# Kernel tuning notes

Hardware: AMD Instinct MI355X
Metric: run time of the kernel (lower is better)

Reference implementation:

```python
"""Hybrid bidirectional encoder trunk (parallel head groups, Hymba-style) applied to two request groups
with shared weights.

Inputs:
  x_prompt (BATCH, SEQ, D_MODEL), x_sample (DEC_BATCH, DEC_SEQ, D_MODEL)
  meta_tokens (N_META, D_MODEL) prepended to every sequence, dropped from outputs.
Each of DEPTH layers:
  h += 0.5 * SwiGLU1(RMSNorm(h))                                   (macaron half-step)
  u  = RMSNorm(h) @ w_in   -> [q | k | v | conv_B | conv_C | conv_h]
  attention head group: GQA, per-head RMS q/k norm, 2-D axial rotary, bidirectional, 128-query blocks
  conv head group: B * dwconv3_centred(C * h)
  h += concat(per-head RMSNorm(attn), per-group RMSNorm(conv)) @ w_out
  h += 0.5 * SwiGLU2(RMSNorm(h))                                   (macaron half-step)
Final RMSNorm. Outputs: y_prompt (BATCH, SEQ, D_MODEL), y_sample (DEC_BATCH, DEC_SEQ, D_MODEL).
"""
import jax, jax.numpy as jnp
from jax import lax

D_MODEL = 1024
BATCH = 4
SEQ = 4096
DEPTH = 4
DEC_BATCH = 8
DEC_SEQ = 8192

N_META = 16
GRID_W = 64
HEAD_DIM = 64
ATTN_WIDTH = 512
N_Q_HEADS = ATTN_WIDTH // HEAD_DIM
N_KV_HEADS = 2
KV_GROUP = N_Q_HEADS // N_KV_HEADS
KV_WIDTH = N_KV_HEADS * HEAD_DIM
CONV_WIDTH = D_MODEL - ATTN_WIDTH
CONV_GROUPS = CONV_WIDTH // HEAD_DIM
D_FF = 2816
Q_BLOCK = 128
ROPE_THETA = 10000.0
ROPE_PAIRS_AXIS = HEAD_DIM // 4
EPS = 1e-6
IN_WIDTH = ATTN_WIDTH + 2 * KV_WIDTH + 3 * CONV_WIDTH
SPLIT_POINTS = (ATTN_WIDTH,
                ATTN_WIDTH + KV_WIDTH,
                ATTN_WIDTH + 2 * KV_WIDTH,
                ATTN_WIDTH + 2 * KV_WIDTH + CONV_WIDTH,
                ATTN_WIDTH + 2 * KV_WIDTH + 2 * CONV_WIDTH)


def rms_norm(x, g):
    xf = x.astype(jnp.float32)
    y = xf * lax.rsqrt(jnp.mean(xf * xf, axis=-1, keepdims=True) + EPS)
    return (y * g.astype(jnp.float32)).astype(x.dtype)


def group_rms_norm(x, g, n_groups):
    b, l, w = x.shape
    xf = x.astype(jnp.float32).reshape(b, l, n_groups, w // n_groups)
    y = xf * lax.rsqrt(jnp.mean(xf * xf, axis=-1, keepdims=True) + EPS)
    return (y.reshape(b, l, w) * g.astype(jnp.float32)).astype(x.dtype)


def swiglu(x, w_gate, w_up, w_down):
    return (jax.nn.silu(x @ w_gate) * (x @ w_up)) @ w_down


def rope_tables(n_tokens):
    rows = n_tokens // GRID_W
    row = jnp.repeat(jnp.arange(rows, dtype=jnp.float32), GRID_W)
    col = jnp.tile(jnp.arange(GRID_W, dtype=jnp.float32), rows)
    row = jnp.concatenate([jnp.zeros((N_META,), jnp.float32), row])
    col = jnp.concatenate([jnp.zeros((N_META,), jnp.float32), col])
    freqs = ROPE_THETA ** (-jnp.arange(ROPE_PAIRS_AXIS, dtype=jnp.float32) / ROPE_PAIRS_AXIS)
    ang = jnp.concatenate([row[:, None] * freqs, col[:, None] * freqs], axis=-1)
    return jnp.cos(ang), jnp.sin(ang)


def apply_rope(x, cos, sin):
    b, l, h, d = x.shape
    xf = x.astype(jnp.float32).reshape(b, l, h, d // 2, 2)
    x0, x1 = xf[..., 0], xf[..., 1]
    c = cos[None, :, None, :]
    s = sin[None, :, None, :]
    out = jnp.stack([x0 * c - x1 * s, x0 * s + x1 * c], axis=-1)
    return out.reshape(b, l, h, d).astype(x.dtype)


def attend(qb, k, v):
    s = jnp.einsum("bqhgd,bkhd->bhgqk", qb, k, preferred_element_type=jnp.float32)
    p = jax.nn.softmax(s * (HEAD_DIM ** -0.5), axis=-1).astype(v.dtype)
    return jnp.einsum("bhgqk,bkhd->bqhgd", p, v)


def attention_group(a_q, a_k, a_v, q_gain, k_gain, cos, sin):
    b, l, _ = a_q.shape
    q = rms_norm(a_q.reshape(b, l, N_Q_HEADS, HEAD_DIM), q_gain)
    k = rms_norm(a_k.reshape(b, l, N_KV_HEADS, HEAD_DIM), k_gain)
    v = a_v.reshape(b, l, N_KV_HEADS, HEAD_DIM)
    q = apply_rope(q, cos, sin).reshape(b, l, N_KV_HEADS, KV_GROUP, HEAD_DIM)
    k = apply_rope(k, cos, sin)
    o_meta = attend(q[:, :N_META], k, v).reshape(b, N_META, ATTN_WIDTH)
    n = l - N_META
    n_blk = n // Q_BLOCK
    q_blocks = q[:, N_META:].reshape(b, n_blk, Q_BLOCK, N_KV_HEADS, KV_GROUP, HEAD_DIM)
    q_blocks = jnp.moveaxis(q_blocks, 1, 0)
    o = lax.map(lambda qb: attend(qb, k, v), q_blocks)
    o = jnp.moveaxis(o, 0, 1).reshape(b, n, ATTN_WIDTH)
    return jnp.concatenate([o_meta, o], axis=1)


def conv_group(c_b, c_c, c_h, w, bias):
    u = c_c * c_h
    up = jnp.pad(u, ((0, 0), (1, 1), (0, 0)))
    y = up[:, :-2] * w[0] + up[:, 1:-1] * w[1] + up[:, 2:] * w[2] + bias
    return c_b * y


def trunk(x, meta_tokens, ffn1_norm, ffn1_w_gate, ffn1_w_up, ffn1_w_down, mix_norm, w_in,
          q_norm, k_norm, conv_w, conv_b, attn_out_norm, conv_out_norm, w_out,
          ffn2_norm, ffn2_w_gate, ffn2_w_up, ffn2_w_down, final_norm):
    b, n, d = x.shape
    meta = jnp.broadcast_to(meta_tokens[None].astype(x.dtype), (b, N_META, d))
    h = jnp.concatenate([meta, x], axis=1)
    cos, sin = rope_tables(n)
    for l in range(DEPTH):
        h = h + 0.5 * swiglu(rms_norm(h, ffn1_norm[l]), ffn1_w_gate[l], ffn1_w_up[l], ffn1_w_down[l])
        u = rms_norm(h, mix_norm[l]) @ w_in[l]
        a_q, a_k, a_v, c_b, c_c, c_h = jnp.split(u, SPLIT_POINTS, axis=-1)
        y_att = attention_group(a_q, a_k, a_v, q_norm[l], k_norm[l], cos, sin)
        y_conv = conv_group(c_b, c_c, c_h, conv_w[l], conv_b[l])
        y_att = group_rms_norm(y_att, attn_out_norm[l], N_Q_HEADS)
        y_conv = group_rms_norm(y_conv, conv_out_norm[l], CONV_GROUPS)
        h = h + jnp.concatenate([y_att, y_conv], axis=-1) @ w_out[l]
        h = h + 0.5 * swiglu(rms_norm(h, ffn2_norm[l]), ffn2_w_gate[l], ffn2_w_up[l], ffn2_w_down[l])
    return rms_norm(h[:, N_META:], final_norm)


def setup_inputs(seed: int = 0) -> dict:
    key = jax.random.key(seed)
    ks = jax.random.split(key, 24)
    f32 = jnp.float32

    def nrm(k, shape, scale):
        return jax.random.normal(k, shape, f32) * scale

    def gain(k, shape):
        return 1.0 + 0.01 * jax.random.normal(k, shape, f32)

    return {
        "x_prompt": nrm(ks[0], (BATCH, SEQ, D_MODEL), 1.0),
        "x_sample": nrm(ks[1], (DEC_BATCH, DEC_SEQ, D_MODEL), 1.0),
        "meta_tokens": nrm(ks[2], (N_META, D_MODEL), 1.0),
        "ffn1_norm": gain(ks[3], (DEPTH, D_MODEL)),
        "ffn1_w_gate": nrm(ks[4], (DEPTH, D_MODEL, D_FF), D_MODEL ** -0.5),
        "ffn1_w_up": nrm(ks[5], (DEPTH, D_MODEL, D_FF), D_MODEL ** -0.5),
        "ffn1_w_down": nrm(ks[6], (DEPTH, D_FF, D_MODEL), D_FF ** -0.5),
        "mix_norm": gain(ks[7], (DEPTH, D_MODEL)),
        "w_in": nrm(ks[8], (DEPTH, D_MODEL, IN_WIDTH), D_MODEL ** -0.5),
        "q_norm": gain(ks[9], (DEPTH, HEAD_DIM)),
        "k_norm": gain(ks[10], (DEPTH, HEAD_DIM)),
        "conv_w": nrm(ks[11], (DEPTH, 3, CONV_WIDTH), 3 ** -0.5),
        "conv_b": nrm(ks[12], (DEPTH, CONV_WIDTH), 0.01),
        "attn_out_norm": gain(ks[13], (DEPTH, ATTN_WIDTH)),
        "conv_out_norm": gain(ks[14], (DEPTH, CONV_WIDTH)),
        "w_out": nrm(ks[15], (DEPTH, D_MODEL, D_MODEL), D_MODEL ** -0.5),
        "ffn2_norm": gain(ks[16], (DEPTH, D_MODEL)),
        "ffn2_w_gate": nrm(ks[17], (DEPTH, D_MODEL, D_FF), D_MODEL ** -0.5),
        "ffn2_w_up": nrm(ks[18], (DEPTH, D_MODEL, D_FF), D_MODEL ** -0.5),
        "ffn2_w_down": nrm(ks[19], (DEPTH, D_FF, D_MODEL), D_FF ** -0.5),
        "final_norm": gain(ks[20], (D_MODEL,)),
    }


def reference(x_prompt, x_sample, meta_tokens, ffn1_norm, ffn1_w_gate, ffn1_w_up, ffn1_w_down,
              mix_norm, w_in, q_norm, k_norm, conv_w, conv_b, attn_out_norm, conv_out_norm, w_out,
              ffn2_norm, ffn2_w_gate, ffn2_w_up, ffn2_w_down, final_norm):
    y_prompt = trunk(x_prompt, meta_tokens, ffn1_norm, ffn1_w_gate, ffn1_w_up, ffn1_w_down,
                     mix_norm, w_in, q_norm, k_norm, conv_w, conv_b, attn_out_norm, conv_out_norm,
                     w_out, ffn2_norm, ffn2_w_gate, ffn2_w_up, ffn2_w_down, final_norm)
    y_sample = trunk(x_sample, meta_tokens, ffn1_norm, ffn1_w_gate, ffn1_w_up, ffn1_w_down,
                     mix_norm, w_in, q_norm, k_norm, conv_w, conv_b, attn_out_norm, conv_out_norm,
                     w_out, ffn2_norm, ffn2_w_gate, ffn2_w_up, ffn2_w_down, final_norm)
    return (y_prompt, y_sample)
```

## Files before the change

kernel.hip:

```cpp
#include <hip/hip_runtime.h>
#include <hip/hip_cooperative_groups.h>
#include <hip/hip_bf16.h>
#include <cstdio>
#include <cstdint>
#include <cmath>
namespace cg = cooperative_groups;
namespace pg8 {
#define PG8_LAS __attribute__((address_space(3)))
typedef unsigned short bf16_t;
typedef short bf16x8 __attribute__((ext_vector_type(8)));
typedef float f32x4 __attribute__((ext_vector_type(4)));
typedef unsigned u32x4 __attribute__((ext_vector_type(4)));
constexpr int BM = 256, BK = 64, HALF = 128, HTB = HALF * BK * 2  , STAGE_BYTES = 8 * HTB, NXCD = 8, WGM = 8;

__host__ __device__ __forceinline__ int lds_byte(int r, int c) { const int st = (r >> 4) * 2 + (c >> 5), rr = r & 15, cc = c & 31, ob = rr * 64 + cc * 2; return st * 1024 + (ob ^ (((ob >> 9) & 1) << 5)); }
__host__ __device__ __forceinline__ void stage_rc(int b, int& R, int& C) { const int st = b / 1024, sb = b % 1024, swz = sb ^ (((sb >> 9) & 1) << 5); R = (st >> 1) * 16 + swz / 64; C = (st & 1) * 32 + (swz % 64) / 2; }
__host__ __device__ __forceinline__ int perm32(int rho) { const int n = rho >> 4, i = rho & 15; return 8 * (i >> 2) + 4 * n + (i & 3); }

struct Unit { int pm, pn; };
struct Gemm { const bf16_t* A; const bf16_t* Bt; int M, N, K; };

struct StaticOrder {
    int nM, nN, nwg, G, c;
    __host__ __device__ void init(int M, int N, int G_, int c_) { nM = M / BM; nN = N / BM; nwg = nM * nN; G = G_; c = c_; }
// ... 239 lines not shown
#undef PG8_WAIT_V
#undef PG8_WAIT_L
#undef PG8_BAR
#undef PG8_SCHED
}
}

namespace attn_body {
using bf16=__hip_bfloat16;
using bf16x8=__attribute__((ext_vector_type(8)))short;
using s16x4=__attribute__((ext_vector_type(4)))short;
using f32x16=__attribute__((ext_vector_type(16)))float;
using u32x4=__attribute__((ext_vector_type(4)))unsigned;
constexpr int D=64,QP=512,KP=128,OP=1024;
typedef float f32x4 __attribute__((ext_vector_type(4)));
constexpr int NW=8,QBLK=32,QB=QBLK*NW,KVBLK=64;
__device__ __forceinline__ int crow(int r,int hi){return (r&3)+8*(r>>2)+4*hi;}
#define SBAR() __builtin_amdgcn_sched_barrier(0)
#define ATTN_STORE16(p,v) (*(u32x4*)(p)=(v))
__device__ __forceinline__ void mmask(f32x16&p0,f32x16&p1,bool any,bool all){
  const float NEG=-INFINITY;
  #pragma unroll
  for(int r=0;r<16;++r){p1[r]=any?NEG:p1[r]; p0[r]=((r>=8)?any:all)?NEG:p0[r];}
}
constexpr int NSLOT=3, SLOTB=8192;
constexpr int LDS_K=0, LDS_V=NSLOT*SLOTB, LDS_WS=2*NSLOT*SLOTB, LDS_OST=LDS_WS+NW*64*4, LDS_BYTES=LDS_OST+NW*4096;
constexpr float C2=0.125f*1.4426950408889634f;
__device__ __forceinline__ void glds16(const void*gsrc,unsigned lds_dst){unsigned keep;
  asm volatile("s_mov_b32 %0, m0\n\ts_mov_b32 m0, %2\n\ts_nop 0\n\tglobal_load_lds_dwordx4 %1, off\n\ts_mov_b32 m0, %0":"=&s"(keep):"v"(gsrc),"s"(lds_dst):"memory");}
__device__ __forceinline__ float max3f(float a,float b,float c){float r;asm("v_max3_f32 %0, %1, %2, %3":"=v"(r):"v"(a),"v"(b),"v"(c));return r;}
__device__ __forceinline__ float max2f(float a,float b){float r;asm("v_max_f32_e32 %0, %1, %2":"=v"(r):"v"(a),"v"(b));return r;}
__device__ __forceinline__ float fadd_s(float a,float b){float r;asm("v_add_f32_e32 %0, %1, %2":"=v"(r):"v"(a),"v"(b));return r;}
__device__ __forceinline__ float fsub_s(float a,float b){float r;asm("v_sub_f32_e32 %0, %1, %2":"=v"(r):"v"(a),"v"(b));return r;}
typedef float f32x2_t __attribute__((ext_vector_type(2))); typedef __bf16 bf16x2_t __attribute__((ext_vector_type(2)));
__device__ __forceinline__ unsigned cvtpk_s(float lo,float hi){f32x2_t v={lo,hi};bf16x2_t b=__builtin_convertvector(v,bf16x2_t);return __builtin_bit_cast(unsigned,b);}
#define WAIT_BAR(N) asm volatile("s_waitcnt vmcnt(" #N ") lgkmcnt(0)\n\ts_barrier":::"memory")

__device__ __forceinline__ void qkt(f32x16&p0,f32x16&p1,const char*Kslot,const bf16x8*qr,const f32x16&negm,int r32,int hi){
  const char*kb=Kslot+hi*1024+r32*16;
  #pragma unroll
  for(int d0=0;d0<4;++d0){
    const bf16x8 b0=*reinterpret_cast<const bf16x8*>(kb+d0*2048);
    const bf16x8 b1=*reinterpret_cast<const bf16x8*>(kb+d0*2048+512);
    if(d0==0){p0=__builtin_amdgcn_mfma_f32_32x32x16_bf16(b0,qr[0],negm,0,0,0);p1=__builtin_amdgcn_mfma_f32_32x32x16_bf16(b1,qr[0],negm,0,0,0);}
    else{p0=__builtin_amdgcn_mfma_f32_32x32x16_bf16(b0,qr[d0],p0,0,0,0);p1=__builtin_amdgcn_mfma_f32_32x32x16_bf16(b1,qr[d0],p1,0,0,0);}}
}
typedef __attribute__((address_space(3))) const char* lds_cptr;
typedef short v4i16_t __attribute__((ext_vector_type(4)));
__device__ __forceinline__ void kload8(bf16x8*kf,lds_cptr kp){
  kf[0]=*(const __attribute__((address_space(3))) bf16x8*)(kp);      kf[1]=*(const __attribute__((address_space(3))) bf16x8*)(kp+512);
  kf[2]=*(const __attribute__((address_space(3))) bf16x8*)(kp+2048); kf[3]=*(const __attribute__((address_space(3))) bf16x8*)(kp+2560);
  kf[4]=*(const __attribute__((address_space(3))) bf16x8*)(kp+4096); kf[5]=*(const __attribute__((address_space(3))) bf16x8*)(kp+4608);
  kf[6]=*(const __attribute__((address_space(3))) bf16x8*)(kp+6144); kf[7]=*(const __attribute__((address_space(3))) bf16x8*)(kp+6656);
}
__device__ __forceinline__ void kload2(bf16x8*kf,lds_cptr kp,int j){ kf[2*j]=*(const __attribute__((address_space(3))) bf16x8*)(kp+j*2048); kf[2*j+1]=*(const __attribute__((address_space(3))) bf16x8*)(kp+j*2048+512); }
__device__ __forceinline__ s16x4 vtr(lds_cptr p){ return __builtin_bit_cast(s16x4,__builtin_amdgcn_ds_read_tr16_b64_v4i16((__attribute__((address_space(3))) v4i16_t*)p)); }
__device__ __forceinline__ float rowmax(const f32x16&p0,const f32x16&p1){
  float a=max3f(p0[0],p0[1],p1[0]),b=max3f(p0[2],p0[3],p1[1]);a=max3f(a,p1[2],p1[3]);
  #pragma unroll
  for(int r=4;r<16;r+=4){a=max3f(a,p0[r],p0[r+1]);b=max3f(b,p0[r+2],p0[r+3]);a=max3f(a,p1[r],p1[r+1]);b=max3f(b,p1[r+2],p1[r+3]);}
  const float m=max2f(a,b);
  auto rr=__builtin_amdgcn_permlane32_swap(__float_as_uint(m),__float_as_uint(m),false,false);
  return max2f(__uint_as_float(rr[0]),__uint_as_float(rr[1]));
}
__device__ __forceinline__ void pv(f32x16*o,int vb,bf16x8 pa0,bf16x8 pa1,bf16x8 pa2,bf16x8 pa3){
  #pragma unroll
  for(int d0=0;d0<2;++d0){s16x4 lo[4],hi[4];
    #pragma unroll
    for(int ks=0;ks<4;++ks){
      asm volatile("ds_read_b64_tr_b16 %0,%1 offset:%c2":"=&v"(lo[ks]):"v"(vb),"i"(d0*4096+ks*1024):"memory");
      asm volatile("ds_read_b64_tr_b16 %0,%1 offset:%c2":"=&v"(hi[ks]):"v"(vb),"i"(d0*4096+ks*1024+512):"memory");}
    asm volatile("s_waitcnt lgkmcnt(0)":::"memory");SBAR();
    #define PK(k) (bf16x8){lo[k][0],lo[k][1],lo[k][2],lo[k][3],hi[k][0],hi[k][1],hi[k][2],hi[k][3]}
    o[d0]=__builtin_amdgcn_mfma_f32_32x32x16_bf16(pa0,PK(0),o[d0],0,0,0);
    o[d0]=__builtin_amdgcn_mfma_f32_32x32x16_bf16(pa1,PK(1),o[d0],0,0,0);
    o[d0]=__builtin_amdgcn_mfma_f32_32x32x16_bf16(pa2,PK(2),o[d0],0,0,0);
    o[d0]=__builtin_amdgcn_mfma_f32_32x32x16_bf16(pa3,PK(3),o[d0],0,0,0);
    #undef PK
  }
}

template<int THRL> __device__ __forceinline__ void attn_unit(long qrow0,int is_meta,long kvbase,int NR,long metarow,int h,const bf16*Q,const bf16*__restrict__ K,const bf16*__restrict__ V,bf16*O,char*shm){
  int tid_=threadIdx.x; asm volatile("":"+v"(tid_)); const int tid=tid_,lane=tid&63,r32=lane&31,hi=lane>>5; const int wid=__builtin_amdgcn_readfirstlane(tid>>6);
  const long qrow_l=is_meta?(metarow+(long)((wid*QBLK+r32)&63)):(qrow0+wid*QBLK+r32);
  const bf16*Qw=Q+qrow_l*QP+h*D;
  const bf16*Kh=K+(h>>2)*D,*Vh=V+(h>>2)*D;
  const unsigned lds0=(unsigned)(uintptr_t)shm;
  float*wsf=(float*)(shm+LDS_WS)+wid*64;
  const bf16*ksrc=Kh+(long)lane*KP+wid*8;
  const bf16*vsrc=Vh+(long)(16*(wid&3)+(lane>>2))*KP+(wid>>2)*32+(lane&3)*8;
  #define TROW(t) (kvbase+(long)(t)*KVBLK)
  const unsigned kdst=lds0+LDS_K+wid*1024, vdst=lds0+LDS_V+wid*1024;
  #define DMA_K(t,slot) glds16(ksrc+TROW(t)*KP,(unsigned)__builtin_amdgcn_readfirstlane(kdst+(slot)))
  #define DMA_V(t,slot) glds16(vsrc+TROW(t)*KP,(unsigned)__builtin_amdgcn_readfirstlane(vdst+(slot)))
  const int vb0=(int)(lds0+LDS_V)+((lane>>4)&1)*32+(lane&3)*8+(4*hi+((lane&15)>>2))*64;
  const char*Kbase=shm+LDS_K; bf16x8 kf[8];
  const lds_cptr shm3=(lds_cptr)shm; const lds_cptr kp0=shm3+LDS_K+hi*1024+r32*16; const lds_cptr vp0=shm3+LDS_V+((lane>>4)&1)*32+(lane&3)*8+(4*hi+((lane&15)>>2))*64;
  const int NT=NR+2;
  DMA_K(0,0);DMA_V(0,0);DMA_K(1,SLOTB);
  bf16x8 qr[4];
  #pragma unroll
  for(int d0=0;d0<4;++d0)qr[d0]=*reinterpret_cast<const bf16x8*>(&Qw[d0*16+hi*8]);
  float mhat=0.f,l_reg=0.f;f32x16 o[2];o[0]=f32x16{};o[1]=f32x16{};f32x16 negm=f32x16{};asm volatile("":"+v"(negm));
  #define CMASK(P0,P1,t) do{ mmask(P0,P1,(t)>=NT-2,(t)==NT-1); }while(0)
  bool resc=false;
  #define START(P0,P1) do{ const float rm=rowmax(P0,P1); resc=false; \
    { const float dl=rm; mhat=fadd_s(mhat,dl); \
      _Pragma("unroll") for(int r=0;r<16;++r){P0[r]=fsub_s(P0[r],dl);P1[r]=fsub_s(P1[r],dl);} \
      _Pragma("unroll") for(int r=0;r<16;++r)negm[r]=-mhat; asm volatile("":"+v"(negm)); } \
    _Pragma("unroll") for(int r=0;r<16;++r)P0[r]=__builtin_amdgcn_exp2f(P0[r]); }while(0)
  #define RESC() do{ if(resc){ asm volatile("s_waitcnt lgkmcnt(0)":::"memory"); \
      _Pragma("unroll") for(int d_=0;d_<2;++d_) _Pragma("unroll") for(int r=0;r<16;++r)o[d_][r]*=wsf[crow(r,hi)]; } }while(0)
  f32x16 pA0,pA1,pB0,pB1;
  int sl_prev=0,sl_cur=0,sl_next=SLOTB;
  #define ROT() do{sl_prev=sl_cur;sl_cur=sl_next;sl_next=(sl_next==(NSLOT-1)*SLOTB)?0:sl_next+SLOTB;}while(0)
  DMA_K(2,2*SLOTB);
  WAIT_BAR(3);
  qkt(pA0,pA1,Kbase,qr,negm,r32,hi);asm volatile("s_nop 15\n\ts_nop 7":"+v"(pA0),"+v"(pA1));
  START(pA0,pA1);
  _Pragma("unroll") for(int r=0;r<16;++r)pA1[r]=__builtin_amdgcn_exp2f(pA1[r]);
  WAIT_BAR(0);
  DMA_K(3,0);DMA_V(1,SLOTB);
  ROT();
  kload8(kf,kp0+sl_cur);
  WAIT_BAR(2);
  s16x4 vlo[8],vhi[8]; u32x4 pw0,pw1,pw2,pw3;
  #define PKW(P,B) cvtpk_s(P[B],P[B+1])
  #define PAF(k) __builtin_bit_cast(bf16x8,pw##k)
  #define VFR(i) (bf16x8){vlo[i][0],vlo[i][1],vlo[i][2],vlo[i][3],vhi[i][0],vhi[i][1],vhi[i][2],vhi[i][3]}
  #define PIN(x) asm volatile("":"+v"(x))
  #define MX3(a,b,c) __builtin_fmaxf(__builtin_fmaxf((a),(b)),(c))
  #define GAPA(MF,A0,A1,A2,A3,W0,W1,PW) do{ MF; sacc+=A0; sacc+=A1; sacc+=A2; sacc+=A3; PIN(sacc); W0; W1; PIN(PW); SBAR(); }while(0)
  #define EX(v) __builtin_amdgcn_exp2f(v)
  #define GAPB(MF,X,B) do{ MF; X[B]=EX(X[B]); X[B+1]=EX(X[B+1]); X[B+2]=EX(X[B+2]); X[B+3]=EX(X[B+3]); PIN(X); SBAR(); }while(0)
  #define VRD(i) do{ vlo[i]=vtr(vp_+(((i)>>2)*4096+((i)&3)*1024)); vhi[i]=vtr(vp_+(((i)>>2)*4096+((i)&3)*1024+512)); }while(0)
  #define KRD(G,j) do{ if(G){ kload2(kf,kp0+sl_next,j); SBAR(); } }while(0)
  #define STEP(C0,C1,P0,P1,t,GK,GV,GL) do{ SBAR(); \
    const lds_cptr vp_=vp0+sl_prev; \
    VRD(0); SBAR(); float sacc=(P0[0]+P0[1]); \
    GAPA(C0=__builtin_amdgcn_mfma_f32_32x32x16_bf16(kf[0],qr[0],negm,0,0,0), P0[2],P0[3],P0[4],P0[5],     pw0[0]=PKW(P0,0), pw0[1]=PKW(P0,2), pw0); \
    VRD(4); SBAR(); GAPA(C1=__builtin_amdgcn_mfma_f32_32x32x16_bf16(kf[1],qr[0],negm,0,0,0), P0[6],P0[7],P0[8],P0[9],     pw0[2]=PKW(P0,4), pw0[3]=PKW(P0,6), pw0); \
    VRD(1); SBAR(); GAPA(C0=__builtin_amdgcn_mfma_f32_32x32x16_bf16(kf[2],qr[1],C0,0,0,0),   P0[10],P0[11],P0[12],P0[13], pw1[0]=PKW(P0,8), pw1[1]=PKW(P0,10), pw1); \
    VRD(5); SBAR(); GAPA(C1=__builtin_amdgcn_mfma_f32_32x32x16_bf16(kf[3],qr[1],C1,0,0,0),   P0[14],P0[15],P1[0],P1[1],   pw1[2]=PKW(P0,12),pw1[3]=PKW(P0,14), pw1); \
    VRD(2); SBAR(); GAPA(C0=__builtin_amdgcn_mfma_f32_32x32x16_bf16(kf[4],qr[2],C0,0,0,0),   P1[2],P1[3],P1[4],P1[5],     pw2[0]=PKW(P1,0), pw2[1]=PKW(P1,2), pw2); \
    VRD(6); SBAR(); GAPA(C1=__builtin_amdgcn_mfma_f32_32x32x16_bf16(kf[5],qr[2],C1,0,0,0),   P1[6],P1[7],P1[8],P1[9],     pw2[2]=PKW(P1,4), pw2[3]=PKW(P1,6), pw2); \
    VRD(3); SBAR(); GAPA(C0=__builtin_amdgcn_mfma_f32_32x32x16_bf16(kf[6],qr[3],C0,0,0,0),   P1[10],P1[11],P1[12],P1[13], pw3[0]=PKW(P1,8), pw3[1]=PKW(P1,10), pw3); \
    VRD(7); SBAR(); GAPA(C1=__builtin_amdgcn_mfma_f32_32x32x16_bf16(kf[7],qr[3],C1,0,0,0),   P1[14],P1[15],0.f,0.f,       pw3[2]=PKW(P1,12),pw3[3]=PKW(P1,14), pw3); \
    l_reg+=sacc; \
    if(GK){DMA_K((t)+3,sl_cur);} if(GV){DMA_V((t)+1,sl_next);} \
    CMASK(C0,C1,t); \
    { float a=MX3(C0[0],C0[1],C1[0]),b=MX3(C0[2],C0[3],C1[1]); a=MX3(a,C1[2],C1[3]); \
      _Pragma("unroll") for(int r=4;r<16;r+=4){a=MX3(a,C0[r],C0[r+1]);b=MX3(b,C0[r+2],C0[r+3]);a=MX3(a,C1[r],C1[r+1]);b=MX3(b,C1[r+2],C1[r+3]);} \
      float rm=__builtin_fmaxf(a,b); { auto rr=__builtin_amdgcn_permlane32_swap(__float_as_uint(rm),__float_as_uint(rm),false,false); rm=__builtin_fmaxf(__uint_as_float(rr[0]),__uint_as_float(rr[1])); } \
      resc=false; \
      if(__builtin_expect(__any(rm>(float)THRL),0)){ const float dl=__builtin_fmaxf(rm,0.f); mhat+=dl; \
        _Pragma("unroll") for(int r=0;r<16;++r){C0[r]-=dl;C1[r]-=dl;} \
        _Pragma("unroll") for(int r=0;r<16;++r)negm[r]=-mhat; asm volatile("":"+v"(negm)); \
        const float f=__builtin_amdgcn_exp2f(-dl); l_reg*=f; if(hi==0)wsf[r32]=f; resc=true; } } \
    SBAR(); \
    GAPB(o[0]=__builtin_amdgcn_mfma_f32_32x32x16_bf16(PAF(0),VFR(0),o[0],0,0,0), C0,0); \
    GAPB(o[1]=__builtin_amdgcn_mfma_f32_32x32x16_bf16(PAF(0),VFR(4),o[1],0,0,0), C0,4); \
    KRD(GL,0); GAPB(o[0]=__builtin_amdgcn_mfma_f32_32x32x16_bf16(PAF(1),VFR(1),o[0],0,0,0), C0,8); \
    KRD(GL,1); GAPB(o[1]=__builtin_amdgcn_mfma_f32_32x32x16_bf16(PAF(1),VFR(5),o[1],0,0,0), C0,12); \
    KRD(GL,2); GAPB(o[0]=__builtin_amdgcn_mfma_f32_32x32x16_bf16(PAF(2),VFR(2),o[0],0,0,0), C1,0); \
    KRD(GL,3); GAPB(o[1]=__builtin_amdgcn_mfma_f32_32x32x16_bf16(PAF(2),VFR(6),o[1],0,0,0), C1,4); \
    GAPB(o[0]=__builtin_amdgcn_mfma_f32_32x32x16_bf16(PAF(3),VFR(3),o[0],0,0,0), C1,8); \
    GAPB(o[1]=__builtin_amdgcn_mfma_f32_32x32x16_bf16(PAF(3),VFR(7),o[1],0,0,0), C1,12); \
    }while(0)
  int t=1;
  #undef CMASK
  #define CMASK(P0,P1,t) do{}while(0)
  for(;t+5<NT;t+=2){
    STEP(pB0,pB1,pA0,pA1,t,true,true,true);     WAIT_BAR(2); RESC(); ROT();
    STEP(pA0,pA1,pB0,pB1,t+1,true,true,true);   WAIT_BAR(2); RESC(); ROT();
  }
  #undef CMASK
  #define CMASK(P0,P1,t) do{ mmask(P0,P1,(t)>=NT-2,(t)==NT-1); }while(0)
  #define ENDW(tt) do{ if((tt)+3<NT){WAIT_BAR(2);} else if((tt)+2<NT){WAIT_BAR(1);} else {WAIT_BAR(0);} }while(0)
  for(;t+1<NT;t+=2){
    STEP(pB0,pB1,pA0,pA1,t,(t+3<NT),(t+1<NT),(t+1<NT));       ENDW(t);   RESC(); ROT();
    STEP(pA0,pA1,pB0,pB1,t+1,(t+4<NT),(t+2<NT),(t+2<NT));     ENDW(t+1); RESC(); ROT();
  }
  STEP(pB0,pB1,pA0,pA1,NT-1,false,false,false); RESC();
  { float sacc=pB0[0]+pB0[1]; _Pragma("unroll") for(int r=2;r<16;++r)sacc+=pB0[r]; _Pragma("unroll") for(int r=0;r<16;++r)sacc+=pB1[r]; l_reg+=sacc;
    pw0=(u32x4){PKW(pB0,0),PKW(pB0,2),PKW(pB0,4),PKW(pB0,6)};pw1=(u32x4){PKW(pB0,8),PKW(pB0,10),PKW(pB0,12),PKW(pB0,14)};pw2=(u32x4){PKW(pB1,0),PKW(pB1,2),PKW(pB1,4),PKW(pB1,6)};pw3=(u32x4){PKW(pB1,8),PKW(pB1,10),PKW(pB1,12),PKW(pB1,14)};
    SBAR(); pv(o,vb0+sl_cur,PAF(0),PAF(1),PAF(2),PAF(3)); }
  #undef PKW
  #undef PAF
  #undef VFR
  #undef PIN
  #undef MX3
  #undef GAPA
  #undef GAPB
  #undef EX
  #undef VRD
  #undef KRD
  #undef STEP
  #undef ENDW
  {auto rr=__builtin_amdgcn_permlane32_swap(__float_as_uint(l_reg),__float_as_uint(l_reg),false,false);l_reg=__uint_as_float(rr[0])+__uint_as_float(rr[1]);}
  if(hi==0)wsf[32+r32]=l_reg;asm volatile("s_waitcnt lgkmcnt(0)":::"memory");
  float rli[16];
  #pragma unroll
  for(int r=0;r<16;++r)rli[r]=__builtin_amdgcn_rcpf(wsf[32+crow(r,hi)]);
  { bf16*stg=(bf16*)(shm+LDS_OST)+wid*2048;
    #pragma unroll
    for(int r=0;r<16;++r){const int orow=crow(r,hi);
      #pragma unroll
      for(int d0=0;d0<2;++d0)stg[orow*64+d0*32+r32]=__float2bfloat16(o[d0][r]*rli[r]);}
    asm volatile("s_waitcnt lgkmcnt(0)":::"memory");
    #pragma unroll
    for(int i=0;i<4;++i){const int row=i*8+(lane>>3),ch=lane&7; const u32x4 w=*(const u32x4*)(stg+row*64+ch*8);
      float x[8];
      #pragma unroll
      for(int e=0;e<4;++e){x[2*e]=__uint_as_float(w[e]<<16); x[2*e+1]=__uint_as_float(w[e]&0xffff0000u);}
      float ss=((x[0]*x[0]+x[1]*x[1])+(x[2]*x[2]+x[3]*x[3]))+((x[4]*x[4]+x[5]*x[5])+(x[6]*x[6]+x[7]*x[7]));
      ss+=__shfl_xor(ss,1); ss+=__shfl_xor(ss,2); ss+=__shfl_xor(ss,4);
      const float rn=rsqrtf(ss*(1.0f/64.0f)+1e-6f);
      u32x4 v; v.x=cvtpk_s(x[0]*rn,x[1]*rn); v.y=cvtpk_s(x[2]*rn,x[3]*rn); v.z=cvtpk_s(x[4]*rn,x[5]*rn); v.w=cvtpk_s(x[6]*rn,x[7]*rn);
      const long orow_g=is_meta?(metarow+row):(qrow0+wid*QBLK+row);
      const bool ok=(!is_meta)||(wid==0&&row<16);
      if(ok) ATTN_STORE16(O+orow_g*OP+h*D+ch*8,v);} }
  asm volatile("s_waitcnt lgkmcnt(0)\n\ts_barrier":::"memory");
  #undef DMA_K
  #undef TROW
  #undef DMA_V
  #undef CMASK
  #undef START
  #undef RESC
  #undef ROT
}
constexpr int ATTN_LDS_BYTES=LDS_BYTES;
#undef SBAR
#undef WAIT_BAR
}

constexpr int NWAVES = 8;
constexpr int DM = 1024, DFF = 2816, NIN = 2304, DEPTH = 4;
constexpr int NREAL = 81920, MB = 81920, MP = 82688;
constexpr int NSEQ = 12;
constexpr size_t MiB = 1u << 20;
constexpr size_t WS_CTL = 0, WS_ROPE = 4096, WS_STATS = 32768, WS_W = 6 * MiB, WS_H = 165 * MiB, WS_BIG = 327 * MiB;
constexpr size_t WS_END = WS_BIG + (size_t)MP * 2816 * 2;
constexpr size_t W_GU = (size_t)2 * DFF * DM, W_D = (size_t)DM * DFF, W_IN = (size_t)NIN * DM, W_OUT = (size_t)DM * DM;
constexpr size_t WL_1GU = 0, WL_1D = WL_1GU + W_GU, WL_IN = WL_1D + W_D, WL_OUT = WL_IN + W_IN, WL_2GU = WL_OUT + W_OUT, WL_2D = WL_2GU + W_GU, WL_SZ = WL_2D + W_D;
static_assert(WS_STATS + (size_t)MP * 16 * 4 <= WS_W && WS_W + WL_SZ * 2 * DEPTH <= WS_H && WS_H + (size_t)MP * DM * 2 <= WS_BIG, "ws map");
constexpr int RING_BYTES = 131072, LDS_BYTES = 147456;
static_assert(attn_body::ATTN_LDS_BYTES <= RING_BYTES, "attention LDS");

#define LAS __attribute__((address_space(3)))
typedef unsigned short bf16;
typedef unsigned v4u __attribute__((ext_vector_type(4)));
typedef float f32x4 __attribute__((ext_vector_type(4)));
__device__ __forceinline__ unsigned f2bf(float f) { unsigned u = __builtin_bit_cast(unsigned, f); return (u + 0x7fffu + ((u >> 16) & 1u)) >> 16; }
__device__ __forceinline__ unsigned pk2(float lo, float hi) { return f2bf(lo) | (f2bf(hi) << 16); }
__device__ __forceinline__ float bflo(unsigned w) { return __builtin_bit_cast(float, w << 16); }
__device__ __forceinline__ float bfhi(unsigned w) { return __builtin_bit_cast(float, w & 0xffff0000u); }
__device__ __forceinline__ float wave_sum(float v) {
#pragma unroll
    for (int o = 1; o < 64; o <<= 1) v += __shfl_xor(v, o);
    return v;
}
__device__ __forceinline__ void tr_item(const float* W, int K, int N, const float* gain, bf16* WT, int drow0, LAS float* scr, int k0, int n0, int lane) {
#pragma unroll 8
    for (int i = 0; i < 32; ++i) { const int kk = 2 * i + (lane >> 5); const float g = gain ? gain[k0 + kk] : 1.0f; scr[kk * 33 + (lane & 31)] = g * W[(size_t)(k0 + kk) * N + n0 + (lane & 31)]; }
    asm volatile("s_waitcnt lgkmcnt(0)" ::: "memory");
    const int c = lane & 7;
#pragma unroll
    for (int j = 0; j < 4; ++j) { const int n = (lane >> 3) + 8 * j; const LAS float* s = scr + (8 * c) * 33 + n;
        v4u o; o.x = pk2(s[0 * 33], s[1 * 33]); o.y = pk2(s[2 * 33], s[3 * 33]); o.z = pk2(s[4 * 33], s[5 * 33]); o.w = pk2(s[6 * 33], s[7 * 33]);
        *(v4u*)(WT + (size_t)(drow0 + n) * K + k0 + 8 * c) = o; }
    asm volatile("s_waitcnt lgkmcnt(0)" ::: "memory");
}
__device__ __forceinline__ int win_drow(int n0) {
    if (n0 < 1280) { const int hd = n0 >> 6, bj = (n0 >> 5) & 1; return 256 * (hd >> 2) + 128 * bj + 32 * (hd & 3); }
    if (n0 < 1792) { const int t = (n0 - 1280) >> 7, w = (n0 - 1280) & 127; return 1280 + 256 * t + w; }
    { const int t = (n0 - 1792) >> 7, w = (n0 - 1792) & 127; return 1280 + 256 * t + 128 + w; }
}
__device__ __forceinline__ long seq_base(int q) { return q < 4 ? 4096L * q : 16384L + 8192L * (q - 4); }

struct Args { const float* in[21]; float* out; unsigned char* ws; };

__global__ void __launch_bounds__(NWAVES * 64, 2) hymba_fwd(Args args) {
    extern __shared__ __attribute__((aligned(16))) unsigned char lds[];
    cg::grid_group grid = cg::this_grid();
    const int tid = threadIdx.x, lane0 = tid & 63, wave = __builtin_amdgcn_readfirstlane(tid >> 6);
    const int G = gridDim.x, bx = blockIdx.x;
    const int gw = bx * NWAVES + wave, NGW = G * NWAVES;
    unsigned char* ws = args.ws;
    unsigned* ctl = (unsigned*)(ws + WS_CTL);
    float* rope = (float*)(ws + WS_ROPE);
    float* stats = (float*)(ws + WS_STATS);
    bf16* Wb = (bf16*)(ws + WS_W);
    bf16* HB = (bf16*)(ws + WS_H);
    bf16* BIG = (bf16*)(ws + WS_BIG);
    bf16* ACT = BIG;
    bf16* Qb = BIG; bf16* Kb = BIG + (size_t)MP * 512; bf16* Vb = BIG + (size_t)MP * 640; bf16* CBb = BIG + (size_t)MP * 768; bf16* Ub = BIG + (size_t)MP * 1280; bf16* Yb = BIG + (size_t)MP * 1792;
    LAS unsigned char* ldsp = (LAS unsigned char*)lds;
    const float* x_prompt = args.in[0]; const float* x_sample = args.in[1]; const float* meta = args.in[2];

    {
        const int lane = lane0;
        if (bx == 0 && tid < 64) ctl[tid] = 0u;
        { const int gt = bx * (NWAVES * 64) + tid;
          if (gt < 2048) { const int pos = gt >> 4, i = gt & 15; const double fr = exp2(-(double)i * (13.287712379549449 / 16.0)); double s, c; sincos((double)pos * fr, &s, &c); rope[2 * gt] = (float)c; rope[2 * gt + 1] = (float)s; } }
        LAS float* scr = (LAS float*)(ldsp + wave * 16384);
        constexpr int I_GU = 16 * 88, I_D = 44 * 32, I_IN = 16 * 72, I_OUT = 16 * 32, I_L = 4 * I_GU + 2 * I_D + I_IN + I_OUT;
        for (int it = gw; it < DEPTH * I_L; it += NGW) {
            const int l = it / I_L; int r = it % I_L; bf16* WL = Wb + (size_t)l * WL_SZ;
            if (r < 4 * I_GU) { const int which = r / I_GU; r %= I_GU; const int kb = r / 88, nb = r % 88, n0 = 32 * nb;
                const float* W = args.in[(which < 2 ? 4 : 17) + (which & 1)] + (size_t)l * DM * DFF; const float* gn = args.in[which < 2 ? 3 : 16] + l * DM;
                tr_item(W, DM, DFF, gn, WL + (which < 2 ? WL_1GU : WL_2GU), 256 * (n0 >> 7) + (n0 & 127) + ((which & 1) ? 128 : 0), scr, 64 * kb, n0, lane); continue; }
            r -= 4 * I_GU;
            if (r < 2 * I_D) { const int which = r / I_D; r %= I_D; const int kb = r / 32, nb = r % 32;
                tr_item(args.in[which ? 19 : 6] + (size_t)l * DFF * DM, DFF, DM, nullptr, WL + (which ? WL_2D : WL_1D), 32 * nb, scr, 64 * kb, 32 * nb, lane); continue; }
            r -= 2 * I_D;
            if (r < I_IN) { const int kb = r / 72, nb = r % 72;
                tr_item(args.in[8] + (size_t)l * DM * NIN, DM, NIN, args.in[7] + l * DM, WL + WL_IN, win_drow(32 * nb), scr, 64 * kb, 32 * nb, lane); continue; }
            r -= I_IN;
            { const int kb = r / 32, nb = r % 32; const int k0 = 64 * kb;
              const float* gn = (k0 < 512) ? (args.in[13] + l * 512 + 0) : (args.in[14] + l * 512 - 512);
              tr_item(args.in[15] + (size_t)l * DM * DM, DM, DM, gn, WL + WL_OUT, 32 * nb, scr, k0, 32 * nb, lane); }
        }
        for (int row = gw; row < MP; row += NGW) {
            const float* src = nullptr;
            if (row < 16384) src = x_prompt + (size_t)row * DM; else if (row < NREAL) src = x_sample + (size_t)(row - 16384) * DM;
            else { const int i = (row - MB) & 63; if (i < 16) src = meta + (size_t)i * DM; }
            f32x4 v[4]; float ss = 0.f;
#pragma unroll
            for (int j = 0; j < 4; ++j) { v[j] = src ? ((const f32x4*)src)[lane + 64 * j] : (f32x4){0.f, 0.f, 0.f, 0.f}; ss += (v[j][0] * v[j][0] + v[j][1] * v[j][1]) + (v[j][2] * v[j][2] + v[j][3] * v[j][3]); }
            ss = wave_sum(ss);
#pragma unroll
            for (int j = 0; j < 4; ++j) {
                ((unsigned long long*)(HB + (size_t)row * DM))[lane + 64 * j] = (unsigned long long)pk2(v[j][0], v[j][1]) | ((unsigned long long)pk2(v[j][2], v[j][3]) << 32); }
            if (lane < 16) stats[(size_t)row * 16 + lane] = (lane == 0) ? ss : 0.f;
        }
    }
    grid.sync();

    for (int l = 0; l < DEPTH; ++l) {
        const bf16* WL = Wb + (size_t)l * WL_SZ;
        for (int s = 0; s < 2; ++s) {
            if (s == 1) {
#ifndef NO_WIN
                { pg8::Gemm g{HB, WL + WL_IN, MP, NIN, DM}; pg8::StaticOrder S; S.init(MP, NIN, G, bx);
                  pg8::EpiWin E{Qb, Kb, Vb, CBb, Ub, stats, args.in[9] + l * 64, args.in[10] + l * 64, rope};
                  pg8::gemm_phase<pg8::EpiWin, pg8::StaticOrder, true, true>(ldsp, g, S, E); }
#endif

                grid.sync();
                {
                    int lane = lane0; asm volatile("" : "+v"(lane));
                    const float* cw = args.in[11] + (size_t)l * 3 * 512; const float* cbias = args.in[12] + (size_t)l * 512;
                    f32x4 w0[2], w1[2], w2[2], bb[2];
#pragma unroll
                    for (int j = 0; j < 2; ++j) { w0[j] = *(const f32x4*)(cw + 8 * lane + 4 * j); w1[j] = *(const f32x4*)(cw + 512 + 8 * lane + 4 * j); w2[j] = *(const f32x4*)(cw + 1024 + 8 * lane + 4 * j); bb[j] = *(const f32x4*)(cbias + 8 * lane + 4 * j); }
                    for (int row = gw; row < MP; row += NGW) {
                        long prev = -1, next = -1; bool valid = true;
                        if (row < NREAL) { const int q = row < 16384 ? (row >> 12) : 4 + ((row - 16384) >> 13); const int nlen = row < 16384 ? 4096 : 8192; const int n = row & (nlen - 1);
                            prev = (n == 0) ? (long)(MB + 64 * q + 15) : (long)row - 1; next = (n == nlen - 1) ? -1L : (long)row + 1; }
                        else { const int q = (row - MB) >> 6, i = (row - MB) & 63; valid = i < 16; prev = (i == 0) ? -1L : (long)row - 1; next = (i == 15) ? seq_base(q) : (long)row + 1; }
                        v4u* yo = (v4u*)(Yb + (size_t)row * 1024 + 512) + lane;
                        if (!valid) { *yo = (v4u){0u, 0u, 0u, 0u}; *((v4u*)(Yb + (size_t)row * 1024) + lane) = (v4u){0u, 0u, 0u, 0u}; continue; }
                        const v4u uc = *((const v4u*)(Ub + (size_t)row * 512) + lane);
                        const v4u up = prev >= 0 ? *((const v4u*)(Ub + (size_t)prev * 512) + lane) : (v4u){0u, 0u, 0u, 0u};
                        const v4u un = next >= 0 ? *((const v4u*)(Ub + (size_t)next * 512) + lane) : (v4u){0u, 0u, 0u, 0u};
                        const v4u cbv = *((const v4u*)(CBb + (size_t)row * 512) + lane);
                        float y[8]; float ss = 0.f;
#pragma unroll
                        for (int e = 0; e < 8; ++e) { const int wi = e >> 1; const bool hi_ = e & 1;
                            const float a = hi_ ? bfhi(up[wi]) : bflo(up[wi]), b = hi_ ? bfhi(uc[wi]) : bflo(uc[wi]), c = hi_ ? bfhi(un[wi]) : bflo(un[wi]), d = hi_ ? bfhi(cbv[wi]) : bflo(cbv[wi]);
                            const float t = a * w0[e >> 2][e & 3] + b * w1[e >> 2][e & 3] + c * w2[e >> 2][e & 3] + bb[e >> 2][e & 3];
                            y[e] = d * t; ss += y[e] * y[e]; }
                        ss += __shfl_xor(ss, 1); ss += __shfl_xor(ss, 2); ss += __shfl_xor(ss, 4);
                        const float rn = rsqrtf(ss * (1.0f / 64.0f) + 1e-6f);
                        v4u o; o.x = pk2(y[0] * rn, y[1] * rn); o.y = pk2(y[2] * rn, y[3] * rn); o.z = pk2(y[4] * rn, y[5] * rn); o.w = pk2(y[6] * rn, y[7] * rn);
                        *yo = o;
                    }
                    __syncthreads();
                    LAS volatile unsigned* qslot = (LAS volatile unsigned*)(ldsp + RING_BYTES);
                    constexpr int NU_S = 8 * 8 * 33, NU_P = 4 * 8 * 17, NU = NU_S + NU_P;
                    for (;;) {
                        if (tid == 0) qslot[0] = atomicAdd(ctl + l, 1u);
                        __syncthreads();
                        const int idx = __builtin_amdgcn_readfirstlane((int)qslot[0]);
                        if (idx >= NU) break;
                        int q, rem, nqb;
                        if (idx < NU_S) { q = 4 + idx / 264; rem = idx % 264; nqb = 32; } else { const int i2 = idx - NU_S; q = i2 / 136; rem = i2 % 136; nqb = 16; }
                        const int h = rem / (nqb + 1), b = rem % (nqb + 1);
                        const long sb = seq_base(q);
#ifndef NO_ATT
                        attn_body::attn_unit<8>(sb + 256L * b, b == nqb ? 1 : 0, sb + 64L * q, nqb * 4, (long)(MB + 64 * q), h,
                            (const attn_body::bf16*)Qb, (const attn_body::bf16*)Kb, (const attn_body::bf16*)Vb, (attn_body::bf16*)Yb, (char*)lds);
#endif

                    }
                }
                grid.sync();
#ifndef NO_WOUT
                { const int Mr = (l == DEPTH - 1) ? NREAL : MP; pg8::Gemm g{Yb, WL + WL_OUT, Mr, DM, DM}; pg8::StaticOrder S; S.init(Mr, DM, G, bx);
                  pg8::EpiResid E{HB, stats, 1.0f};
                  pg8::gemm_phase<pg8::EpiResid, pg8::StaticOrder, true, true>(ldsp, g, S, E); }
#endif

                grid.sync();
            }
#ifndef NO_GU
            { const int Mr = (l == DEPTH - 1 && s == 1) ? NREAL : MP; pg8::Gemm g{HB, WL + (s ? WL_2GU : WL_1GU), Mr, 2 * DFF, DM}; pg8::StaticOrder S; S.init(Mr, 2 * DFF, G, bx);
              pg8::EpiGateUp E{ACT, stats, DFF};
              pg8::gemm_phase<pg8::EpiGateUp, pg8::StaticOrder, true, true>(ldsp, g, S, E); }
#endif

            grid.sync();
#ifndef NO_DOWN
            { const int Mr = (l == DEPTH - 1 && s == 1) ? NREAL : MP; pg8::Gemm g{ACT, WL + (s ? WL_2D : WL_1D), Mr, DM, DFF}; pg8::StaticOrder S; S.init(Mr, DM, G, bx);
              pg8::EpiResid E{HB, stats, 0.5f};
              pg8::gemm_phase<pg8::EpiResid, pg8::StaticOrder, true, true>(ldsp, g, S, E); }
#endif

            grid.sync();
        }
    }
    {
        int lane = lane0; asm volatile("" : "+v"(lane));
        const float* fn = args.in[20]; f32x4 gnv[4];
#pragma unroll
        for (int j = 0; j < 4; ++j) gnv[j] = ((const f32x4*)fn)[lane + 64 * j];
        for (int row = gw; row < NREAL; row += NGW) {
            f32x4 v[4]; float ss = 0.f;
#pragma unroll
            for (int j = 0; j < 4; ++j) { const unsigned long long w = ((const unsigned long long*)(HB + (size_t)row * DM))[lane + 64 * j]; const unsigned lo = (unsigned)w, hi = (unsigned)(w >> 32);
                v[j][0] = bflo(lo); v[j][1] = bfhi(lo); v[j][2] = bflo(hi); v[j][3] = bfhi(hi); ss += (v[j][0] * v[j][0] + v[j][1] * v[j][1]) + (v[j][2] * v[j][2] + v[j][3] * v[j][3]); }
            const float rs = rsqrtf(wave_sum(ss) * (1.0f / 1024.0f) + 1e-6f);
#pragma unroll
            for (int j = 0; j < 4; ++j) ((f32x4*)(args.out + (size_t)row * DM))[lane + 64 * j] = v[j] * rs * gnv[j];
        }
    }
}

extern "C" void kernel_launch(void* const* d_in, const int* in_sizes, int n_in, void* d_out, int out_size, void* d_ws, size_t ws_size, hipStream_t stream) {
    static int grid = 0;
    if (grid == 0) {
        if (n_in != 21 || out_size != NREAL * DM || ws_size < WS_END || in_sizes[8] != DEPTH * DM * NIN) {
            fprintf(stderr, "kernel_launch: unexpected shapes: n_in %d out %d ws %zu (need %zu) w_in %d\n", n_in, out_size, ws_size, (size_t)WS_END, n_in > 8 ? in_sizes[8] : -1); grid = -1; return; }
        int dev = 0, cus = 0, per_cu = 0;
        (void)hipGetDevice(&dev); (void)hipDeviceGetAttribute(&cus, hipDeviceAttributeMultiprocessorCount, dev);
        if (hipFuncSetAttribute((const void*)hymba_fwd, hipFuncAttributeMaxDynamicSharedMemorySize, LDS_BYTES) != hipSuccess) { fprintf(stderr, "kernel_launch: hipFuncSetAttribute failed\n"); grid = -1; return; }
        (void)hipOccupancyMaxActiveBlocksPerMultiprocessor(&per_cu, (const void*)hymba_fwd, NWAVES * 64, LDS_BYTES);
        if (per_cu < 1) { fprintf(stderr, "kernel_launch: occupancy query says %d blocks per CU\n", per_cu); per_cu = 1; }
        (void)hipGetLastError();
        grid = cus;
    }
    if (grid < 0) return;
    Args a{};
    for (int i = 0; i < 21; ++i) a.in[i] = (const float*)d_in[i];
    a.out = (float*)d_out; a.ws = (unsigned char*)d_ws;
    void* kargs[] = {&a};
    hipError_t e = hipLaunchCooperativeKernel((const void*)hymba_fwd, dim3(grid), dim3(NWAVES * 64), kargs, LDS_BYTES, stream);
    if (e != hipSuccess) fprintf(stderr, "cooperative launch failed: %s (grid %d)\n", hipGetErrorString(e), grid);
}
```

Baseline: 19.46 ms.

## Batch meta-token attention per KV group and fold conv rows into work queue

Meta-token query blocks are now handled once per KV group: a single unit computes four query heads at 16 rows each, where previously one unit per head computed 64 rows and kept only 16. The depthwise-conv head-group pass no longer runs as a separate sweep before attention. Its rows are split into 64-row chunks and added as extra items in the atomic work queue, so conv work fills in alongside attention units. This removes wasted meta-block compute and lets the conv pass overlap with attention load imbalance, at the cost of more complex unit indexing and an extra block barrier per conv chunk.

```diff
diff --git a/kernel.hip b/kernel.hip
--- a/kernel.hip
+++ b/kernel.hip
@@ -345,8 +345,9 @@
 
 template<int THRL> __device__ __forceinline__ void attn_unit(long qrow0,int is_meta,long kvbase,int NR,long metarow,int h,const bf16*Q,const bf16*__restrict__ K,const bf16*__restrict__ V,bf16*O,char*shm){
   int tid_=threadIdx.x; asm volatile("":"+v"(tid_)); const int tid=tid_,lane=tid&63,r32=lane&31,hi=lane>>5; const int wid=__builtin_amdgcn_readfirstlane(tid>>6);
-  const long qrow_l=is_meta?(metarow+(long)((wid*QBLK+r32)&63)):(qrow0+wid*QBLK+r32);
-  const bf16*Qw=Q+qrow_l*QP+h*D;
+  const long qrow_l=is_meta?(metarow+(long)(r32&15)):(qrow0+wid*QBLK+r32);
+  const int h_l=is_meta?(h+2*(wid&1)+(r32>>4)):h;
+  const bf16*Qw=Q+qrow_l*QP+h_l*D;
   const bf16*Kh=K+(h>>2)*D,*Vh=V+(h>>2)*D;
   const unsigned lds0=(unsigned)(uintptr_t)shm;
   float*wsf=(float*)(shm+LDS_WS)+wid*64;
@@ -480,9 +481,10 @@
       ss+=__shfl_xor(ss,1); ss+=__shfl_xor(ss,2); ss+=__shfl_xor(ss,4);
       const float rn=rsqrtf(ss*(1.0f/64.0f)+1e-6f);
       u32x4 v; v.x=cvtpk_s(x[0]*rn,x[1]*rn); v.y=cvtpk_s(x[2]*rn,x[3]*rn); v.z=cvtpk_s(x[4]*rn,x[5]*rn); v.w=cvtpk_s(x[6]*rn,x[7]*rn);
-      const long orow_g=is_meta?(metarow+row):(qrow0+wid*QBLK+row);
-      const bool ok=(!is_meta)||(wid==0&&row<16);
-      if(ok) ATTN_STORE16(O+orow_g*OP+h*D+ch*8,v);} }
+      const long orow_g=is_meta?(metarow+(row&15)):(qrow0+wid*QBLK+row);
+      const int h_o=is_meta?(h+2*wid+(row>>4)):h;
+      const bool ok=(!is_meta)||(wid<2);
+      if(ok) ATTN_STORE16(O+orow_g*OP+h_o*D+ch*8,v);} }
   asm volatile("s_waitcnt lgkmcnt(0)\n\ts_barrier":::"memory");
   #undef DMA_K
   #undef TROW
@@ -614,48 +616,53 @@
                 {
                     int lane = lane0; asm volatile("" : "+v"(lane));
                     const float* cw = args.in[11] + (size_t)l * 3 * 512; const float* cbias = args.in[12] + (size_t)l * 512;
-                    f32x4 w0[2], w1[2], w2[2], bb[2];
-#pragma unroll
-                    for (int j = 0; j < 2; ++j) { w0[j] = *(const f32x4*)(cw + 8 * lane + 4 * j); w1[j] = *(const f32x4*)(cw + 512 + 8 * lane + 4 * j); w2[j] = *(const f32x4*)(cw + 1024 + 8 * lane + 4 * j); bb[j] = *(const f32x4*)(cbias + 8 * lane + 4 * j); }
-                    for (int row = gw; row < MP; row += NGW) {
-                        long prev = -1, next = -1; bool valid = true;
-                        if (row < NREAL) { const int q = row < 16384 ? (row >> 12) : 4 + ((row - 16384) >> 13); const int nlen = row < 16384 ? 4096 : 8192; const int n = row & (nlen - 1);
-                            prev = (n == 0) ? (long)(MB + 64 * q + 15) : (long)row - 1; next = (n == nlen - 1) ? -1L : (long)row + 1; }
-                        else { const int q = (row - MB) >> 6, i = (row - MB) & 63; valid = i < 16; prev = (i == 0) ? -1L : (long)row - 1; next = (i == 15) ? seq_base(q) : (long)row + 1; }
-                        v4u* yo = (v4u*)(Yb + (size_t)row * 1024 + 512) + lane;
-                        if (!valid) { *yo = (v4u){0u, 0u, 0u, 0u}; *((v4u*)(Yb + (size_t)row * 1024) + lane) = (v4u){0u, 0u, 0u, 0u}; continue; }
-                        const v4u uc = *((const v4u*)(Ub + (size_t)row * 512) + lane);
-                        const v4u up = prev >= 0 ? *((const v4u*)(Ub + (size_t)prev * 512) + lane) : (v4u){0u, 0u, 0u, 0u};
-                        const v4u un = next >= 0 ? *((const v4u*)(Ub + (size_t)next * 512) + lane) : (v4u){0u, 0u, 0u, 0u};
-                        const v4u cbv = *((const v4u*)(CBb + (size_t)row * 512) + lane);
-                        float y[8]; float ss = 0.f;
-#pragma unroll
-                        for (int e = 0; e < 8; ++e) { const int wi = e >> 1; const bool hi_ = e & 1;
-                            const float a = hi_ ? bfhi(up[wi]) : bflo(up[wi]), b = hi_ ? bfhi(uc[wi]) : bflo(uc[wi]), c = hi_ ? bfhi(un[wi]) : bflo(un[wi]), d = hi_ ? bfhi(cbv[wi]) : bflo(cbv[wi]);
-                            const float t = a * w0[e >> 2][e & 3] + b * w1[e >> 2][e & 3] + c * w2[e >> 2][e & 3] + bb[e >> 2][e & 3];
-                            y[e] = d * t; ss += y[e] * y[e]; }
-                        ss += __shfl_xor(ss, 1); ss += __shfl_xor(ss, 2); ss += __shfl_xor(ss, 4);
-                        const float rn = rsqrtf(ss * (1.0f / 64.0f) + 1e-6f);
-                        v4u o; o.x = pk2(y[0] * rn, y[1] * rn); o.y = pk2(y[2] * rn, y[3] * rn); o.z = pk2(y[4] * rn, y[5] * rn); o.w = pk2(y[6] * rn, y[7] * rn);
-                        *yo = o;
-                    }
-                    __syncthreads();
                     LAS volatile unsigned* qslot = (LAS volatile unsigned*)(ldsp + RING_BYTES);
-                    constexpr int NU_S = 8 * 8 * 33, NU_P = 4 * 8 * 17, NU = NU_S + NU_P;
+                    constexpr int UPG_S = 4 * 32 + 1, UPG_P = 4 * 16 + 1, NU_S = 8 * 2 * UPG_S, NU_P = 4 * 2 * UPG_P, NU = NU_S + NU_P, NCH = MP / 64;
                     for (;;) {
                         if (tid == 0) qslot[0] = atomicAdd(ctl + l, 1u);
                         __syncthreads();
                         const int idx = __builtin_amdgcn_readfirstlane((int)qslot[0]);
-                        if (idx >= NU) break;
-                        int q, rem, nqb;
-                        if (idx < NU_S) { q = 4 + idx / 264; rem = idx % 264; nqb = 32; } else { const int i2 = idx - NU_S; q = i2 / 136; rem = i2 % 136; nqb = 16; }
-                        const int h = rem / (nqb + 1), b = rem % (nqb + 1);
-                        const long sb = seq_base(q);
+                        if (idx >= NU + NCH) break;
+                        if (idx < NU) {
+                            int q, rem, nqb;
+                            if (idx < NU_S) { q = 4 + idx / (2 * UPG_S); rem = idx % (2 * UPG_S); nqb = 32; } else { const int i2 = idx - NU_S; q = i2 / (2 * UPG_P); rem = i2 % (2 * UPG_P); nqb = 16; }
+                            const int upg = 4 * nqb + 1, kvg = rem / upg, r2 = rem % upg;
+                            const int is_meta = (r2 == 4 * nqb) ? 1 : 0, h = is_meta ? 4 * kvg : 4 * kvg + r2 / nqb, b = is_meta ? 0 : r2 % nqb;
+                            const long sb = seq_base(q);
 #ifndef NO_ATT
-                        attn_body::attn_unit<8>(sb + 256L * b, b == nqb ? 1 : 0, sb + 64L * q, nqb * 4, (long)(MB + 64 * q), h,
-                            (const attn_body::bf16*)Qb, (const attn_body::bf16*)Kb, (const attn_body::bf16*)Vb, (attn_body::bf16*)Yb, (char*)lds);
+                            attn_body::attn_unit<8>(sb + 256L * b, is_meta, sb + 64L * q, nqb * 4, (long)(MB + 64 * q), h,
+                                (const attn_body::bf16*)Qb, (const attn_body::bf16*)Kb, (const attn_body::bf16*)Vb, (attn_body::bf16*)Yb, (char*)lds);
 #endif
-
+                        } else {
+                            f32x4 w0[2], w1[2], w2[2], bb[2];
+#pragma unroll
+                            for (int j = 0; j < 2; ++j) { w0[j] = *(const f32x4*)(cw + 8 * lane + 4 * j); w1[j] = *(const f32x4*)(cw + 512 + 8 * lane + 4 * j); w2[j] = *(const f32x4*)(cw + 1024 + 8 * lane + 4 * j); bb[j] = *(const f32x4*)(cbias + 8 * lane + 4 * j); }
+                            const int rbase = (idx - NU) * 64 + wave * 8;
+                            for (int rr = 0; rr < 8; ++rr) {
+                                const int row = rbase + rr;
+                                long prev = -1, next = -1; bool valid = true;
+                                if (row < NREAL) { const int q = row < 16384 ? (row >> 12) : 4 + ((row - 16384) >> 13); const int nlen = row < 16384 ? 4096 : 8192; const int n = row & (nlen - 1);
+                                    prev = (n == 0) ? (long)(MB + 64 * q + 15) : (long)row - 1; next = (n == nlen - 1) ? -1L : (long)row + 1; }
+                                else { const int q = (row - MB) >> 6, i = (row - MB) & 63; valid = i < 16; prev = (i == 0) ? -1L : (long)row - 1; next = (i == 15) ? seq_base(q) : (long)row + 1; }
+                                v4u* yo = (v4u*)(Yb + (size_t)row * 1024 + 512) + lane;
+                                if (!valid) { *yo = (v4u){0u, 0u, 0u, 0u}; *((v4u*)(Yb + (size_t)row * 1024) + lane) = (v4u){0u, 0u, 0u, 0u}; continue; }
+                                const v4u uc = *((const v4u*)(Ub + (size_t)row * 512) + lane);
+                                const v4u up = prev >= 0 ? *((const v4u*)(Ub + (size_t)prev * 512) + lane) : (v4u){0u, 0u, 0u, 0u};
+                                const v4u un = next >= 0 ? *((const v4u*)(Ub + (size_t)next * 512) + lane) : (v4u){0u, 0u, 0u, 0u};
+                                const v4u cbv = *((const v4u*)(CBb + (size_t)row * 512) + lane);
+                                float y[8]; float ss = 0.f;
+#pragma unroll
+                                for (int e = 0; e < 8; ++e) { const int wi = e >> 1; const bool hi_ = e & 1;
+                                    const float a = hi_ ? bfhi(up[wi]) : bflo(up[wi]), b = hi_ ? bfhi(uc[wi]) : bflo(uc[wi]), c = hi_ ? bfhi(un[wi]) : bflo(un[wi]), d = hi_ ? bfhi(cbv[wi]) : bflo(cbv[wi]);
+                                    const float t = a * w0[e >> 2][e & 3] + b * w1[e >> 2][e & 3] + c * w2[e >> 2][e & 3] + bb[e >> 2][e & 3];
+                                    y[e] = d * t; ss += y[e] * y[e]; }
+                                ss += __shfl_xor(ss, 1); ss += __shfl_xor(ss, 2); ss += __shfl_xor(ss, 4);
+                                const float rn = rsqrtf(ss * (1.0f / 64.0f) + 1e-6f);
+                                v4u o; o.x = pk2(y[0] * rn, y[1] * rn); o.y = pk2(y[2] * rn, y[3] * rn); o.z = pk2(y[4] * rn, y[5] * rn); o.w = pk2(y[6] * rn, y[7] * rn);
+                                *yo = o;
+                            }
+                            __syncthreads();
+                        }
                     }
                 }
                 grid.sync();
```

After: 19.23 ms. Within noise of the previous version (-1.2%).
